# Performance work log

Measured on AMD Instinct MI355X. Metric: run time of the kernel, lower is better.

The kernel has to match this reference:

```python
"""Hybrid bidirectional encoder trunk (4 layers) applied to two request groups with shared weights.

Inputs:
  x_prompt (BATCH, SEQ, D_MODEL), x_sample (DEC_BATCH, DEC_SEQ, D_MODEL), plus learned parameters
  (per-layer parameters are stacked along a leading DEPTH axis).
Outputs:
  (y_prompt (BATCH, SEQ, D_MODEL), y_sample (DEC_BATCH, DEC_SEQ, D_MODEL)).

Per layer (pre-RMSNorm, plain residual adds):
  h = h + 1/2 * SwiGLU_1(norm(h))
  u = norm(h); p = u @ w_in   (one combined projection -> q | k | v | conv B | conv C | conv x | gate_attn | gate_conv)
  a = GQA(q, k, v) with per-head RMS-normed q/k and 2-D axial rotary, bidirectional, 128-query blocks -> @ w_o_attn
  c = (B * dwconv3(C * x_conv)) @ w_o_conv
  h = h + (sigmoid(gate_attn) * a + sigmoid(gate_conv) * c) @ w_merge
  h = h + 1/2 * SwiGLU_2(norm(h))
16 learned meta tokens are prepended before layer 1 and dropped after the final RMSNorm.
"""
import jax, jax.numpy as jnp
from jax import lax
import numpy as np

D_MODEL = 1024
BATCH = 4
SEQ = 4096
DEPTH = 4
DEC_BATCH = 16
DEC_SEQ = 2048

N_META = 16
GRID_W = 64
HEAD_DIM = 64
N_Q_HEADS = 16
N_KV_HEADS = 4
Q_PER_KV = N_Q_HEADS // N_KV_HEADS
ATTN_WIDTH = N_Q_HEADS * HEAD_DIM
KV_WIDTH = N_KV_HEADS * HEAD_DIM
CONV_WIDTH = D_MODEL
CONV_K = 3
D_FF = 2816
Q_BLOCK = 128
ROPE_BASE = 10000.0
NORM_EPS = 1e-6
ROPE_HALF = HEAD_DIM // 2
IN_WIDTH = ATTN_WIDTH + 2 * KV_WIDTH + 3 * CONV_WIDTH + 2 * D_MODEL


def rmsnorm(x, g):
    xf = x.astype(jnp.float32)
    y = xf * lax.rsqrt(jnp.mean(xf * xf, axis=-1, keepdims=True) + NORM_EPS)
    return (y * g.astype(jnp.float32)).astype(x.dtype)


def swiglu(x, w_gate, w_up, w_down):
    return (jax.nn.silu(x @ w_gate) * (x @ w_up)) @ w_down


def axial_angles(n_tok):
    """Rotary cos/sin for meta tokens + grid tokens. Returns 4 arrays of shape (N_META + n_tok, ROPE_HALF // 2)."""
    rows = n_tok // GRID_W
    row = jnp.repeat(jnp.arange(rows, dtype=jnp.float32), GRID_W)
    col = jnp.tile(jnp.arange(GRID_W, dtype=jnp.float32), rows)
    meta_row = jnp.full((N_META,), -1.0, dtype=jnp.float32)
    meta_col = jnp.arange(N_META, dtype=jnp.float32)
    row = jnp.concatenate([meta_row, row])
    col = jnp.concatenate([meta_col, col])
    inv_freq = ROPE_BASE ** (-jnp.arange(0, ROPE_HALF, 2, dtype=jnp.float32) / ROPE_HALF)
    ang_r = row[:, None] * inv_freq[None, :]
    ang_c = col[:, None] * inv_freq[None, :]
    return jnp.cos(ang_r), jnp.sin(ang_r), jnp.cos(ang_c), jnp.sin(ang_c)


def rope_rotate(x, cos, sin):
    x1, x2 = jnp.split(x, 2, axis=-1)
    c = cos[None, :, None, :]
    s = sin[None, :, None, :]
    return jnp.concatenate([x1 * c - x2 * s, x2 * c + x1 * s], axis=-1)


def axial_rope(x, angles):
    cos_r, sin_r, cos_c, sin_c = angles
    xf = x.astype(jnp.float32)
    out = jnp.concatenate([rope_rotate(xf[..., :ROPE_HALF], cos_r, sin_r),
                           rope_rotate(xf[..., ROPE_HALF:], cos_c, sin_c)], axis=-1)
    return out.astype(x.dtype)


def blocked_gqa(q, k, v):
    """q: (B, L, Hkv, G, hd) pre-scaled; k, v: (B, L, Hkv, hd). Bidirectional over all L keys.
    Meta-token queries form their own leading block; the real tokens are swept in Q_BLOCK-query blocks."""
    b, l = q.shape[0], q.shape[1]

    def attend(qb):
        s = jnp.einsum('bqkgd,bskd->bkgqs', qb, k).astype(jnp.float32)
        p = jax.nn.softmax(s, axis=-1).astype(v.dtype)
        return jnp.einsum('bkgqs,bskd->bqkgd', p, v)

    meta_out = attend(q[:, :N_META])
    real = q[:, N_META:]
    n_blk = real.shape[1] // Q_BLOCK
    blocks = real.reshape(b, n_blk, Q_BLOCK, N_KV_HEADS, Q_PER_KV, HEAD_DIM).transpose(1, 0, 2, 3, 4, 5)
    out = lax.map(attend, blocks)
    out = out.transpose(1, 0, 2, 3, 4, 5).reshape(b, n_blk * Q_BLOCK, N_KV_HEADS, Q_PER_KV, HEAD_DIM)
    return jnp.concatenate([meta_out, out], axis=1).reshape(b, l, ATTN_WIDTH)


def centred_dwconv(x, w, bias):
    xp = jnp.pad(x, ((0, 0), (1, 1), (0, 0)))
    return w[0] * xp[:, :-2] + w[1] * xp[:, 1:-1] + w[2] * xp[:, 2:] + bias


def token_mixer(u, angles, w_in, conv_w, conv_b, q_norm, k_norm, w_o_attn, w_o_conv, w_merge):
    b, l, _ = u.shape
    p = u @ w_in
    splits = np.cumsum([ATTN_WIDTH, KV_WIDTH, KV_WIDTH, CONV_WIDTH, CONV_WIDTH, CONV_WIDTH, D_MODEL])
    q, k, v, cb, cc, cx, g_attn, g_conv = jnp.split(p, splits, axis=-1)
    q = q.reshape(b, l, N_Q_HEADS, HEAD_DIM)
    k = k.reshape(b, l, N_KV_HEADS, HEAD_DIM)
    v = v.reshape(b, l, N_KV_HEADS, HEAD_DIM)
    q = axial_rope(rmsnorm(q, q_norm), angles) * (HEAD_DIM ** -0.5)
    k = axial_rope(rmsnorm(k, k_norm), angles)
    q = q.reshape(b, l, N_KV_HEADS, Q_PER_KV, HEAD_DIM)
    a = blocked_gqa(q, k, v) @ w_o_attn
    c = (cb * centred_dwconv(cc * cx, conv_w, conv_b)) @ w_o_conv
    merged = jax.nn.sigmoid(g_attn) * a + jax.nn.sigmoid(g_conv) * c
    return merged @ w_merge


def trunk(x, meta_tokens, ffn1_norm, ffn1_w_gate, ffn1_w_up, ffn1_w_down, mix_norm, w_in, conv_w,
          conv_b, q_norm, k_norm, w_o_attn, w_o_conv, w_merge, ffn2_norm, ffn2_w_gate, ffn2_w_up,
          ffn2_w_down, final_norm):
    b, n_tok, _ = x.shape
    meta = jnp.broadcast_to(meta_tokens.astype(x.dtype)[None], (b, N_META, D_MODEL))
    h = jnp.concatenate([meta, x], axis=1)
    angles = axial_angles(n_tok)
    for i in range(DEPTH):
        h = h + 0.5 * swiglu(rmsnorm(h, ffn1_norm[i]), ffn1_w_gate[i], ffn1_w_up[i], ffn1_w_down[i])
        h = h + token_mixer(rmsnorm(h, mix_norm[i]), angles, w_in[i], conv_w[i], conv_b[i], q_norm[i],
                            k_norm[i], w_o_attn[i], w_o_conv[i], w_merge[i])
        h = h + 0.5 * swiglu(rmsnorm(h, ffn2_norm[i]), ffn2_w_gate[i], ffn2_w_up[i], ffn2_w_down[i])
    h = rmsnorm(h, final_norm)
    return h[:, N_META:]


def setup_inputs(seed: int = 0) -> dict:
    key = jax.random.key(seed)
    ks = jax.random.split(key, 24)

    def nrm(k, shape, scale):
        return jax.random.normal(k, shape, dtype=jnp.float32) * scale

    def gain(k, shape):
        return 1.0 + nrm(k, shape, 0.01)

    return {
        "x_prompt": nrm(ks[0], (BATCH, SEQ, D_MODEL), 1.0),
        "x_sample": nrm(ks[1], (DEC_BATCH, DEC_SEQ, D_MODEL), 1.0),
        "meta_tokens": nrm(ks[2], (N_META, D_MODEL), 1.0),
        "ffn1_norm": gain(ks[3], (DEPTH, D_MODEL)),
        "ffn1_w_gate": nrm(ks[4], (DEPTH, D_MODEL, D_FF), D_MODEL ** -0.5),
        "ffn1_w_up": nrm(ks[5], (DEPTH, D_MODEL, D_FF), D_MODEL ** -0.5),
        "ffn1_w_down": nrm(ks[6], (DEPTH, D_FF, D_MODEL), D_FF ** -0.5),
        "mix_norm": gain(ks[7], (DEPTH, D_MODEL)),
        "w_in": nrm(ks[8], (DEPTH, D_MODEL, IN_WIDTH), D_MODEL ** -0.5),
        "conv_w": nrm(ks[9], (DEPTH, CONV_K, CONV_WIDTH), CONV_K ** -0.5),
        "conv_b": nrm(ks[10], (DEPTH, CONV_WIDTH), 0.01),
        "q_norm": gain(ks[11], (DEPTH, HEAD_DIM)),
        "k_norm": gain(ks[12], (DEPTH, HEAD_DIM)),
        "w_o_attn": nrm(ks[13], (DEPTH, ATTN_WIDTH, D_MODEL), ATTN_WIDTH ** -0.5),
        "w_o_conv": nrm(ks[14], (DEPTH, CONV_WIDTH, D_MODEL), CONV_WIDTH ** -0.5),
        "w_merge": nrm(ks[15], (DEPTH, D_MODEL, D_MODEL), D_MODEL ** -0.5),
        "ffn2_norm": gain(ks[16], (DEPTH, D_MODEL)),
        "ffn2_w_gate": nrm(ks[17], (DEPTH, D_MODEL, D_FF), D_MODEL ** -0.5),
        "ffn2_w_up": nrm(ks[18], (DEPTH, D_MODEL, D_FF), D_MODEL ** -0.5),
        "ffn2_w_down": nrm(ks[19], (DEPTH, D_FF, D_MODEL), D_FF ** -0.5),
        "final_norm": gain(ks[20], (D_MODEL,)),
    }


def reference(x_prompt, x_sample, meta_tokens, ffn1_norm, ffn1_w_gate, ffn1_w_up, ffn1_w_down, mix_norm,
              w_in, conv_w, conv_b, q_norm, k_norm, w_o_attn, w_o_conv, w_merge, ffn2_norm, ffn2_w_gate,
              ffn2_w_up, ffn2_w_down, final_norm):
    y_prompt = trunk(x_prompt, meta_tokens, ffn1_norm, ffn1_w_gate, ffn1_w_up, ffn1_w_down, mix_norm, w_in,
                     conv_w, conv_b, q_norm, k_norm, w_o_attn, w_o_conv, w_merge, ffn2_norm, ffn2_w_gate,
                     ffn2_w_up, ffn2_w_down, final_norm)
    y_sample = trunk(x_sample, meta_tokens, ffn1_norm, ffn1_w_gate, ffn1_w_up, ffn1_w_down, mix_norm, w_in,
                     conv_w, conv_b, q_norm, k_norm, w_o_attn, w_o_conv, w_merge, ffn2_norm, ffn2_w_gate,
                     ffn2_w_up, ffn2_w_down, final_norm)
    return (y_prompt, y_sample)
```

## Files before the change

### kernel.hip

```cpp
#include <hip/hip_runtime.h>
#include <hip/hip_cooperative_groups.h>
#include <hip/hip_bf16.h>
#include <cstdio>
#include <cstdint>
#include <cmath>
namespace cg = cooperative_groups;
namespace pg8 {
#define PG8_LAS __attribute__((address_space(3)))
typedef unsigned short bf16_t;
typedef short bf16x8 __attribute__((ext_vector_type(8)));
typedef float f32x4 __attribute__((ext_vector_type(4)));
typedef unsigned u32x4 __attribute__((ext_vector_type(4)));
constexpr int BM = 256, BK = 64, HALF = 128, HTB = HALF * BK * 2  , STAGE_BYTES = 8 * HTB, NXCD = 8, WGM = 8;

__host__ __device__ __forceinline__ int lds_byte(int r, int c) { const int st = (r >> 4) * 2 + (c >> 5), rr = r & 15, cc = c & 31, ob = rr * 64 + cc * 2; return st * 1024 + (ob ^ (((ob >> 9) & 1) << 5)); }
__host__ __device__ __forceinline__ void stage_rc(int b, int& R, int& C) { const int st = b / 1024, sb = b % 1024, swz = sb ^ (((sb >> 9) & 1) << 5); R = (st >> 1) * 16 + swz / 64; C = (st & 1) * 32 + (swz % 64) / 2; }
__host__ __device__ __forceinline__ int perm32(int rho) { const int n = rho >> 4, i = rho & 15; return 8 * (i >> 2) + 4 * n + (i & 3); }

struct Unit { int pm, pn, sub; };
struct Gemm { const bf16_t* A; const bf16_t* Bt; int M, N, K; };

struct StaticOrder {
    int nM, nN, nwg, G, c;
    __host__ __device__ void init(int M, int N, int G_, int c_) { nM = M / BM; nN = N / BM; nwg = nM * nN; G = G_; c = c_; }
// ... 276 lines not shown
    { float a=MX3(C0[0],C0[1],C1[0]),b=MX3(C0[2],C0[3],C1[1]); a=MX3(a,C1[2],C1[3]); \
      _Pragma("unroll") for(int r=4;r<16;r+=4){a=MX3(a,C0[r],C0[r+1]);b=MX3(b,C0[r+2],C0[r+3]);a=MX3(a,C1[r],C1[r+1]);b=MX3(b,C1[r+2],C1[r+3]);} \
      float rm=__builtin_fmaxf(a,b); { auto rr=__builtin_amdgcn_permlane32_swap(__float_as_uint(rm),__float_as_uint(rm),false,false); rm=__builtin_fmaxf(__uint_as_float(rr[0]),__uint_as_float(rr[1])); } \
      resc=false; \
      if(__builtin_expect(__any(rm>(float)THRL),0)){ const float dl=__builtin_fmaxf(rm,0.f); mhat+=dl; \
        _Pragma("unroll") for(int r=0;r<16;++r){C0[r]-=dl;C1[r]-=dl;} \
        _Pragma("unroll") for(int r=0;r<16;++r)negm[r]=-mhat; asm volatile("":"+v"(negm)); \
        const float f=__builtin_amdgcn_exp2f(-dl); l_reg*=f; if(hi==0)wsf[r32]=f; resc=true; } } \
    SBAR(); \
    GAPB(o[0]=__builtin_amdgcn_mfma_f32_32x32x16_bf16(PAF(0),VFR(0),o[0],0,0,0), C0,0); \
    GAPB(o[1]=__builtin_amdgcn_mfma_f32_32x32x16_bf16(PAF(0),VFR(4),o[1],0,0,0), C0,4); \
    KRD(GL,0); GAPB(o[0]=__builtin_amdgcn_mfma_f32_32x32x16_bf16(PAF(1),VFR(1),o[0],0,0,0), C0,8); \
    KRD(GL,1); GAPB(o[1]=__builtin_amdgcn_mfma_f32_32x32x16_bf16(PAF(1),VFR(5),o[1],0,0,0), C0,12); \
    KRD(GL,2); GAPB(o[0]=__builtin_amdgcn_mfma_f32_32x32x16_bf16(PAF(2),VFR(2),o[0],0,0,0), C1,0); \
    KRD(GL,3); GAPB(o[1]=__builtin_amdgcn_mfma_f32_32x32x16_bf16(PAF(2),VFR(6),o[1],0,0,0), C1,4); \
    GAPB(o[0]=__builtin_amdgcn_mfma_f32_32x32x16_bf16(PAF(3),VFR(3),o[0],0,0,0), C1,8); \
    GAPB(o[1]=__builtin_amdgcn_mfma_f32_32x32x16_bf16(PAF(3),VFR(7),o[1],0,0,0), C1,12); \
    }while(0)
  int t=1;
  #undef CMASK
  #define CMASK(P0,P1,t) do{}while(0)
  for(;t+5<NT;t+=2){
    STEP(pB0,pB1,pA0,pA1,t,true,true,true);     WAIT_BAR(2); RESC(); ROT();
    STEP(pA0,pA1,pB0,pB1,t+1,true,true,true);   WAIT_BAR(2); RESC(); ROT();
  }
  #undef CMASK
  #define CMASK(P0,P1,t) do{ if((t)>=NT-2)kmask(P0,P1,L-64*(t),hi);}while(0)
  #define ENDW(tt) do{ if((tt)+3<NT){WAIT_BAR(2);} else if((tt)+2<NT){WAIT_BAR(1);} else {WAIT_BAR(0);} }while(0)
  for(;t+1<NT;t+=2){
    STEP(pB0,pB1,pA0,pA1,t,(t+3<NT),(t+1<NT),(t+1<NT));       ENDW(t);   RESC(); ROT();
    STEP(pA0,pA1,pB0,pB1,t+1,(t+4<NT),(t+2<NT),(t+2<NT));     ENDW(t+1); RESC(); ROT();
  }
  STEP(pB0,pB1,pA0,pA1,NT-1,false,false,false); RESC();
  { float sacc=pB0[0]+pB0[1]; _Pragma("unroll") for(int r=2;r<16;++r)sacc+=pB0[r]; _Pragma("unroll") for(int r=0;r<16;++r)sacc+=pB1[r]; l_reg+=sacc;
    pw0=(u32x4){PKW(pB0,0),PKW(pB0,2),PKW(pB0,4),PKW(pB0,6)};pw1=(u32x4){PKW(pB0,8),PKW(pB0,10),PKW(pB0,12),PKW(pB0,14)};pw2=(u32x4){PKW(pB1,0),PKW(pB1,2),PKW(pB1,4),PKW(pB1,6)};pw3=(u32x4){PKW(pB1,8),PKW(pB1,10),PKW(pB1,12),PKW(pB1,14)};
    SBAR(); pv(o,vb0+sl_cur,PAF(0),PAF(1),PAF(2),PAF(3)); }
  #undef PKW
  #undef PAF
  #undef VFR
  #undef PIN
  #undef MX3
  #undef GAPA
  #undef GAPB
  #undef EX
  #undef VRD
  #undef KRD
  #undef STEP
  #undef ENDW
  {auto rr=__builtin_amdgcn_permlane32_swap(__float_as_uint(l_reg),__float_as_uint(l_reg),false,false);l_reg=__uint_as_float(rr[0])+__uint_as_float(rr[1]);}
  if(hi==0)wsf[32+r32]=l_reg;asm volatile("s_waitcnt lgkmcnt(0)":::"memory");
  float rli[16];
  #pragma unroll
  for(int r=0;r<16;++r)rli[r]=__builtin_amdgcn_rcpf(wsf[32+crow(r,hi)]);
  bf16*Ow=O+(rowbase+q0+rh*QBLK)*QP+(4*kvh+qh)*D;
  { bf16*stg=(bf16*)(shm+LDS_OST)+wid*2048;
    #pragma unroll
    for(int r=0;r<16;++r){const int orow=crow(r,hi);
      #pragma unroll
      for(int d0=0;d0<2;++d0)stg[orow*64+d0*32+r32]=__float2bfloat16(o[d0][r]*rli[r]);}
    asm volatile("s_waitcnt lgkmcnt(0)":::"memory");
    #pragma unroll
    for(int i=0;i<4;++i){const int row=i*8+(lane>>3),ch=lane&7; const u32x4 v=*(const u32x4*)(stg+row*64+ch*8); if(q0+rh*QBLK+row<L)ATTN_STORE16(Ow+(long)row*QP+ch*8,v);} }
  asm volatile("s_waitcnt lgkmcnt(0)\n\ts_barrier":::"memory");
  #undef DMA_K
  #undef DMA_V
  #undef CMASK
  #undef START
  #undef RESC
  #undef ROT
}
constexpr int ATTN_LDS_BYTES=LDS_BYTES;
#undef SBAR
#undef WAIT_BAR
}
constexpr int DM = 1024, FF = 2816, NLAYER = 4;
constexpr int LP = 4112, LS = 2064, NSEQ_P = 4, NSEQ_S = 16, ROWS_P = NSEQ_P * LP  , T_ROWS = ROWS_P + NSEQ_S * LS  ;
constexpr int TPAD = 49664, NMT = TPAD / 256;
constexpr int NWIN = 4608;
constexpr float NORM_EPS = 1e-6f;
constexpr float QSCALE = 0.125f * 1.4426950408889634f;
constexpr int ATT_UNITS_P = NSEQ_P * 4 * 65, ATT_UNITS_S = NSEQ_S * 4 * 33, ATT_UNITS = ATT_UNITS_P + ATT_UNITS_S;

constexpr size_t MiB = 1u << 20;
constexpr size_t WS_CTL = 0;
constexpr size_t WS_ROPE = MiB / 4;
constexpr size_t WS_HMETA = 3 * MiB / 2;
constexpr size_t WS_SSQ = 3 * MiB;
constexpr size_t WS_W = 8 * MiB;
constexpr size_t W_GU1 = 0, W_D1 = W_GU1 + (size_t)5632 * 1024 * 2, W_IN = W_D1 + (size_t)1024 * 2816 * 2, W_GC = W_IN + (size_t)NWIN * 1024 * 2, W_OC = W_GC + 2 * MiB,
                 W_GA = W_OC + 2 * MiB, W_OA = W_GA + 2 * MiB, W_M = W_OA + 2 * MiB, W_GU2 = W_M + 2 * MiB, W_D2 = W_GU2 + (size_t)5632 * 1024 * 2, W_END = W_D2 + (size_t)1024 * 2816 * 2;
constexpr size_t WS_HB = 64 * MiB;
constexpr size_t ROWB = (size_t)TPAD * 1024 * 2;
constexpr size_t WS_BIG = WS_HB + 98 * MiB;
constexpr size_t WS_Q = WS_BIG, WS_K = WS_Q + ROWB, WS_V = WS_K + ROWB / 4, WS_CB = WS_V + ROWB / 4, WS_Z = WS_CB + ROWB, WS_END = WS_Z + ROWB;
constexpr size_t WS_HID = WS_BIG;
constexpr size_t WS_SCR = WS_K;
static_assert(WS_ROPE + (size_t)LP * 64 * 4 <= WS_HMETA && WS_HMETA + (size_t)20 * 16 * 1024 * 4 <= WS_SSQ && WS_SSQ + (size_t)TPAD * 16 * 4 <= WS_W, "d_ws map (small regions)");
static_assert(W_END <= 56 * MiB && ROWB <= 98 * MiB && (size_t)TPAD * FF * 2 <= WS_END - WS_BIG && 256 * 131072 <= ROWB / 2, "d_ws map");

constexpr int RING_BYTES = 131072, MISC_OFF = RING_BYTES + 320, PTAB_OFF = RING_BYTES + 1024, LDS_BYTES = 147456;
constexpr int NWAVES = 8;

#define GAS __attribute__((address_space(1)))
#define LAS __attribute__((address_space(3)))
typedef unsigned short bf16;
typedef unsigned v4u __attribute__((ext_vector_type(4)));
typedef float f32x4 __attribute__((ext_vector_type(4)));
__device__ __forceinline__ unsigned f2bf(float f) { unsigned u = __builtin_bit_cast(unsigned, f); return (u + 0x7fffu + ((u >> 16) & 1u)) >> 16; }
__device__ __forceinline__ unsigned pk2(float lo, float hi) { return pg8::cvt_pk_bf16(lo, hi); }
__device__ __forceinline__ float bflo(unsigned u) { return __builtin_bit_cast(float, u << 16); }
__device__ __forceinline__ float bfhi(unsigned u) { return __builtin_bit_cast(float, u & 0xffff0000u); }
__device__ __forceinline__ float wave_sum(float v) {
#pragma unroll
    for (int o = 1; o < 64; o <<= 1) v += __shfl_xor(v, o);
    return v;
}
__device__ __forceinline__ void rowinfo(int r, int& pos, int& L) {
    if (r < ROWS_P) { L = LP; pos = r % LP; } else if (r < T_ROWS) { L = LS; pos = (r - ROWS_P) % LS; } else { L = 1 << 30; pos = 0; }
}
__device__ __forceinline__ float sigmoidf_(float x) { return __builtin_amdgcn_rcpf(1.0f + __builtin_amdgcn_exp2f(-1.4426950408889634f * x)); }

struct PlainOrder : pg8::StaticOrder {
    const char* A; const char* Bt; size_t tstep;
    __device__ __forceinline__ const char* aptr(const pg8::Unit& u) const { return A + (size_t)u.pm * tstep; }
    __device__ __forceinline__ const char* bptr(const pg8::Unit& u) const { return Bt + (size_t)u.pn * tstep; }
};
struct ChainOrder {
    pg8::StaticOrder base; const char* A[4]; const char* B[4]; size_t tstep;
    __device__ __forceinline__ bool next(int i, pg8::Unit& u) const { if (!base.next(i >> 2, u)) return false; u.sub = i & 3; return true; }
    __device__ __forceinline__ const char* aptr(const pg8::Unit& u) const { const char* p = u.sub == 0 ? A[0] : u.sub == 1 ? A[1] : u.sub == 2 ? A[2] : A[3]; return p + (size_t)u.pm * tstep; }
    __device__ __forceinline__ const char* bptr(const pg8::Unit& u) const { const char* p = u.sub == 0 ? B[0] : u.sub == 1 ? B[1] : u.sub == 2 ? B[2] : B[3]; return p + (size_t)u.pn * tstep; }
    __device__ __forceinline__ void a_ready(const pg8::Unit&) const {}
    __device__ __forceinline__ void done(const pg8::Unit&) const {}
};

using pg8::f32x4; using pg8::u32x4; using pg8::Unit; using pg8::bf16_t;
typedef f32x4 Acc[2][2][4][2];
__device__ __forceinline__ u32x4 pack8(const f32x4 a, const f32x4 b) { u32x4 w; w.x = pk2(a[0], a[1]); w.y = pk2(a[2], a[3]); w.z = pk2(b[0], b[1]); w.w = pk2(b[2], b[3]); return w; }
__device__ __forceinline__ void unpack8(const u32x4 w, f32x4& a, f32x4& b) { a = (f32x4){bflo(w.x), bfhi(w.x), bflo(w.y), bfhi(w.y)}; b = (f32x4){bflo(w.z), bfhi(w.z), bflo(w.w), bfhi(w.w)}; }
__device__ __forceinline__ float rstd_of(const float* ssq, int row) { const f32x4* p = (const f32x4*)(ssq + (size_t)row * 16); const f32x4 a = p[0], b = p[1], c = p[2], d = p[3];
    const float s = (((a[0] + a[1]) + (a[2] + a[3])) + ((b[0] + b[1]) + (b[2] + b[3]))) + (((c[0] + c[1]) + (c[2] + c[3])) + ((d[0] + d[1]) + (d[2] + d[3])));
    return __builtin_amdgcn_rsqf(s * (1.0f / DM) + NORM_EPS); }

struct EpiSwiGLU {
    static constexpr bool PERM = true, AFTER_DRAIN = false;
    bf16_t* hid; const float* ssq;
    __device__ __forceinline__ void operator()(const Acc& acc, const Unit& u, int wr, int wc, int fr, int fq) const {
#pragma unroll
        for (int ai = 0; ai < 2; ++ai)
#pragma unroll
            for (int m = 0; m < 4; ++m) {
                const int row = u.pm * 256 + ai * 128 + wr * 64 + m * 16 + fr; const float rs = rstd_of(ssq, row);
                f32x4 o[2];
#pragma unroll
                for (int n = 0; n < 2; ++n)
#pragma unroll
                    for (int e = 0; e < 4; ++e) { const float g = acc[ai][0][m][n][e] * rs, up = acc[ai][1][m][n][e] * rs; o[n][e] = g * sigmoidf_(g) * up; }
                *(u32x4*)(hid + (size_t)row * FF + u.pn * 128 + wc * 32 + 8 * fq) = pack8(o[0], o[1]);
            }
    }
};
struct EpiResid {
    static constexpr bool PERM = true, AFTER_DRAIN = false;
    bf16_t* hb; float* ssq_out; float scale;
    __device__ __forceinline__ void operator()(const Acc& acc, const Unit& u, int wr, int wc, int fr, int fq) const {
#pragma unroll
        for (int ai = 0; ai < 2; ++ai)
#pragma unroll
            for (int m = 0; m < 4; ++m) {
                const int row = u.pm * 256 + ai * 128 + wr * 64 + m * 16 + fr; const bool ok = row < T_ROWS;
                float ss = 0.f;
                if (ok) {
                    bf16_t* bp = hb + (size_t)row * DM + u.pn * 256 + wc * 32 + 8 * fq;
#pragma unroll
                    for (int bj = 0; bj < 2; ++bj) {
                        f32x4 a, b; unpack8(*(const u32x4*)(bp + bj * 128), a, b);
                        a = a + acc[ai][bj][m][0] * scale; b = b + acc[ai][bj][m][1] * scale;
                        const u32x4 w = pack8(a, b); *(u32x4*)(bp + bj * 128) = w;
                        unpack8(w, a, b);
                        ss += (a[0] * a[0] + a[1] * a[1]) + (a[2] * a[2] + a[3] * a[3]) + (b[0] * b[0] + b[1] * b[1]) + (b[2] * b[2] + b[3] * b[3]);
// ... 24 lines not shown
                    const int row = u.pm * 256 + ai * 128 + wr * 64 + m * 16 + fr; const float rs = rstd_of(ssq, row);
                    int pos, L; rowinfo(row, pos, L);
                    f32x4 x[2][2]; float ss = 0.f;
#pragma unroll
                    for (int bj = 0; bj < 2; ++bj)
#pragma unroll
                        for (int n = 0; n < 2; ++n) { x[bj][n] = acc[ai][bj][m][n] * rs; const f32x4 t = x[bj][n] * x[bj][n]; ss += (t[0] + t[1]) + (t[2] + t[3]); }
                    ss += __shfl_xor(ss, 16); ss += __shfl_xor(ss, 32);
                    const float rn = __builtin_amdgcn_rsqf(ss * (1.0f / 64.0f) + NORM_EPS);
                    bf16_t* dst = pn < 4 ? q + (size_t)row * 1024 + (4 * pn + wc) * 64 + 8 * fq : k + (size_t)row * 256 + wc * 64 + 8 * fq;
#pragma unroll
                    for (int bj = 0; bj < 2; ++bj) {
                        const f32x4 c4 = *(const f32x4*)(rope + ((pos * 2 + bj) * 2 + 0) * 16 + 4 * fq), s4 = *(const f32x4*)(rope + ((pos * 2 + bj) * 2 + 1) * 16 + 4 * fq);
                        const f32x4 y1 = x[bj][0] * rn * G[bj][0], y2 = x[bj][1] * rn * G[bj][1];
                        const f32x4 o1 = y1 * c4 - y2 * s4, o2 = y2 * c4 + y1 * s4;
                        *(u32x4*)(dst + 32 * bj) = pack8(o1, o2);
                    }
                    if (m & 1) asm volatile("" ::: "memory");
                }
        } else if (pn < 10) {
            bf16_t* base; int pitch, c0;
            if (pn == 5) { base = v; pitch = 256; c0 = 0; } else { base = cb; pitch = 1024; c0 = 256 * (pn - 6); }
#pragma unroll
            for (int ai = 0; ai < 2; ++ai)
#pragma unroll
                for (int m = 0; m < 4; ++m) {
                    const int row = u.pm * 256 + ai * 128 + wr * 64 + m * 16 + fr; const float rs = rstd_of(ssq, row);
#pragma unroll
                    for (int bj = 0; bj < 2; ++bj) *(u32x4*)(base + (size_t)row * pitch + c0 + 128 * bj + wc * 32 + 8 * fq) = pack8(acc[ai][bj][m][0] * rs, acc[ai][bj][m][1] * rs);
                }
        } else {
#pragma unroll
            for (int ai = 0; ai < 2; ++ai)
#pragma unroll
                for (int m = 0; m < 4; ++m) {
                    const int row = u.pm * 256 + ai * 128 + wr * 64 + m * 16 + fr; const float rs = rstd_of(ssq, row), rs2 = rs * rs;
                    *(u32x4*)(z + (size_t)row * 1024 + 128 * (pn - 10) + wc * 32 + 8 * fq) = pack8(acc[ai][0][m][0] * acc[ai][1][m][0] * rs2, acc[ai][0][m][1] * acc[ai][1][m][1] * rs2);
                }
        }
    }
};
struct EpiMerge {
    static constexpr bool PERM = true, AFTER_DRAIN = false;
    bf16_t* merged; u32x4* scr; const float* ssq; int tid;
    __device__ __forceinline__ void operator()(const Acc& acc, const Unit& u, int wr, int wc, int fr, int fq) const {
        const int sub = u.sub;
#pragma unroll
        for (int ai = 0; ai < 2; ++ai)
#pragma unroll
            for (int m = 0; m < 4; ++m) {
                const int row = u.pm * 256 + ai * 128 + wr * 64 + m * 16 + fr;
                float rs = 1.f; if ((sub & 1) == 0) rs = rstd_of(ssq, row);
#pragma unroll
                for (int bj = 0; bj < 2; ++bj) {
                    u32x4* mp = (u32x4*)(merged + (size_t)row * DM + u.pn * 256 + bj * 128 + wc * 32 + 8 * fq);
                    u32x4* sp = scr + ((ai * 4 + m) * 2 + bj) * 512 + tid;
                    const f32x4 v0 = acc[ai][bj][m][0], v1 = acc[ai][bj][m][1];
                    if ((sub & 1) == 0) {
                        f32x4 s0, s1;
#pragma unroll
                        for (int e = 0; e < 4; ++e) { s0[e] = sigmoidf_(v0[e] * rs); s1[e] = sigmoidf_(v1[e] * rs); }
                        if (sub == 0) *mp = pack8(s0, s1); else *sp = pack8(s0, s1);
                    } else if (sub == 1) {
                        f32x4 g0, g1; unpack8(*mp, g0, g1); *mp = pack8(g0 * v0, g1 * v1);
                    } else {
                        f32x4 c0, c1, s0, s1; unpack8(*mp, c0, c1); unpack8(*sp, s0, s1); *mp = pack8(c0 + s0 * v0, c1 + s1 * v1);
                    }
                }
                if (m & 1) asm volatile("" ::: "memory");
            }
    }
};

__device__ __forceinline__ void cvt_item(const float* W, int Nsrc, int n0src, const float* gain, bool permqk, bf16* WT, int K, int nrow0, int k0, LAS float* scr, int lane) {
#pragma unroll 8
    for (int i = 0; i < 32; ++i) { const int kk = 2 * i + (lane >> 5); float w = W[(size_t)(k0 + kk) * Nsrc + n0src + (lane & 31)]; if (gain) w *= gain[k0 + kk]; scr[kk * 33 + (lane & 31)] = w; }
    asm volatile("s_waitcnt lgkmcnt(0)" ::: "memory");
    const int c = lane & 7;
#pragma unroll
    for (int j = 0; j < 4; ++j) { const int n = (lane >> 3) + 8 * j; const int ns = permqk ? (16 * ((n >> 2) & 1) + 4 * (n >> 3) + (n & 3)) : n; const LAS float* s = scr + (8 * c) * 33 + ns;
        v4u o; o.x = pk2(s[0 * 33], s[1 * 33]); o.y = pk2(s[2 * 33], s[3 * 33]); o.z = pk2(s[4 * 33], s[5 * 33]); o.w = pk2(s[6 * 33], s[7 * 33]);
        *(GAS v4u*)(WT + (size_t)(nrow0 + n) * K + k0 + 8 * c) = o; }
    asm volatile("s_waitcnt lgkmcnt(0)" ::: "memory");
}
struct Args { const float* in[21]; float* out; unsigned char* ws; int ph_lo, ph_hi; };
struct PT {
    volatile LAS unsigned long long* t;
    __device__ __forceinline__ unsigned long long get(int i) const { const unsigned long long v = t[i]; const unsigned lo = __builtin_amdgcn_readfirstlane((unsigned)v), hi = __builtin_amdgcn_readfirstlane((unsigned)(v >> 32)); return ((unsigned long long)hi << 32) | lo; }
    __device__ __forceinline__ const float* in(int i) const { return (const float*)(const GAS float*)get(i); }
    __device__ __forceinline__ float* out() const { return (float*)(GAS float*)get(21); }
    __device__ __forceinline__ unsigned char* ws() const { return (unsigned char*)(GAS unsigned char*)get(22); }
};

__device__ __forceinline__ void convert_layer(const PT a, unsigned char* ws, int l, LAS unsigned char* lds, int gw, int NGW, int wave, int lane) {
    LAS float* scr = (LAS float*)(lds + wave * 16384);
    bf16* W = (bf16*)(ws + WS_W);
    const size_t ffo = (size_t)l * DM * FF, sqo = (size_t)l * DM * DM;
    const float* win = a.in(8) + (size_t)l * DM * 6656; const float* mixg = a.in(7) + l * DM;
    for (int it = gw; it < 13312; it += NGW) {
        int r = it;
        if (r < 2816) { const int kb = r / 176, nb = r % 176, pn = nb >> 3, t = nb & 7; const float* src = (t >> 2) ? a.in(5) + ffo : a.in(4) + ffo;
            cvt_item(src, FF, 128 * pn + 32 * (t & 3), a.in(3) + l * DM, false, (bf16*)((char*)W + W_GU1), 1024, nb * 32, kb * 64, scr, lane); continue; } r -= 2816;
        if (r < 1408) { const int kb = r / 32, nb = r % 32; cvt_item(a.in(6) + ffo, DM, nb * 32, nullptr, false, (bf16*)((char*)W + W_D1), FF, nb * 32, kb * 64, scr, lane); continue; } r -= 1408;
        if (r < 2304) { const int kb = r / 144, nb = r % 144, pn = nb >> 3, t = nb & 7; int n0; bool pq = false;
            if (pn < 4) { n0 = 64 * (4 * pn + (t & 3)) + 32 * (t >> 2); pq = true; }
            else if (pn == 4) { n0 = 1024 + 64 * (t & 3) + 32 * (t >> 2); pq = true; }
            else if (pn == 5) n0 = 1280 + 32 * t;
            else if (pn < 10) n0 = 1536 + 256 * (pn - 6) + 32 * t;
            else n0 = ((t >> 2) ? 3584 : 2560) + 128 * (pn - 10) + 32 * (t & 3);
            cvt_item(win, 6656, n0, mixg, pq, (bf16*)((char*)W + W_IN), 1024, nb * 32, kb * 64, scr, lane); continue; } r -= 2304;
        if (r < 2560) { const int seg = r / 512, q = r % 512, kb = q / 32, nb = q % 32;
            const float* src; int ns, n0; const float* gn = nullptr; size_t dst;
            if (seg == 0) { src = win; ns = 6656; n0 = 5632 + nb * 32; gn = mixg; dst = W_GC; }
            else if (seg == 1) { src = a.in(14) + sqo; ns = DM; n0 = nb * 32; dst = W_OC; }
            else if (seg == 2) { src = win; ns = 6656; n0 = 4608 + nb * 32; gn = mixg; dst = W_GA; }
            else if (seg == 3) { src = a.in(13) + sqo; ns = DM; n0 = nb * 32; dst = W_OA; }
            else { src = a.in(15) + sqo; ns = DM; n0 = nb * 32; dst = W_M; }
            cvt_item(src, ns, n0, gn, false, (bf16*)((char*)W + dst), 1024, nb * 32, kb * 64, scr, lane); continue; } r -= 2560;
        if (r < 2816) { const int kb = r / 176, nb = r % 176, pn = nb >> 3, t = nb & 7; const float* src = (t >> 2) ? a.in(18) + ffo : a.in(17) + ffo;
            cvt_item(src, FF, 128 * pn + 32 * (t & 3), a.in(16) + l * DM, false, (bf16*)((char*)W + W_GU2), 1024, nb * 32, kb * 64, scr, lane); continue; } r -= 2816;
        { const int kb = r / 32, nb = r % 32; cvt_item(a.in(19) + ffo, DM, nb * 32, nullptr, false, (bf16*)((char*)W + W_D2), FF, nb * 32, kb * 64, scr, lane); }
    }
}

__device__ __forceinline__ void prologue(const PT a, unsigned char* ws, int tid, int wave, int lane, int bid, int G) {
    const int gtid = bid * 512 + tid, GT = G * 512, gw = bid * NWAVES + wave, NGW = G * NWAVES;
    float* ssq = (float*)(ws + WS_SSQ); bf16* hb = (bf16*)(ws + WS_HB); float* rope = (float*)(ws + WS_ROPE);
    for (int i = gtid; i < (TPAD - T_ROWS) * 16; i += GT) ssq[(size_t)T_ROWS * 16 + i] = 0.f;
    for (int i = gtid; i < (TPAD - T_ROWS) * DM / 8; i += GT) ((v4u*)(hb + (size_t)T_ROWS * DM))[i] = (v4u){0u, 0u, 0u, 0u};
    if (gtid < 64) ((unsigned*)(ws + WS_CTL))[gtid] = 0u;
    for (int i = gtid; i < LP * 32; i += GT) {
        const int pos = i >> 5, axis = (i >> 4) & 1, f = i & 15;
        float coord; if (pos < 16) coord = axis ? (float)pos : -1.0f; else { const int t = pos - 16; coord = axis ? (float)(t & 63) : (float)(t >> 6); }
        const float inv = powf(10000.0f, -(float)f * (1.0f / 16.0f)); const float ang = coord * inv;
        float s, c; sincosf(ang, &s, &c);
        rope[((pos * 2 + axis) * 2 + 0) * 16 + f] = c; rope[((pos * 2 + axis) * 2 + 1) * 16 + f] = s;
    }
    for (int r = gw; r < T_ROWS; r += NGW) {
        int pos, L; rowinfo(r, pos, L);
        const float* src;
        if (pos < 16) src = a.in(2) + (size_t)pos * DM;
        else if (r < ROWS_P) src = a.in(0) + ((size_t)(r / LP) * 4096 + pos - 16) * DM;
        else src = a.in(1) + ((size_t)((r - ROWS_P) / LS) * 2048 + pos - 16) * DM;
        f32x4 v[4]; float s = 0.f;
        unsigned long long* o8 = (unsigned long long*)(hb + (size_t)r * DM) + lane;
#pragma unroll
        for (int j = 0; j < 4; ++j) { v[j] = ((const f32x4*)src)[lane + 64 * j];
            const unsigned lo = pk2(v[j][0], v[j][1]), hi = pk2(v[j][2], v[j][3]); o8[64 * j] = (unsigned long long)lo | ((unsigned long long)hi << 32);
            const float a0 = bflo(lo), a1 = bfhi(lo), a2 = bflo(hi), a3 = bfhi(hi); s += (a0 * a0 + a1 * a1) + (a2 * a2 + a3 * a3); }
        s = wave_sum(s);
        if (lane < 16) ssq[(size_t)r * 16 + lane] = lane == 0 ? s : 0.f;
    }
}

__device__ __forceinline__ void conv_phase(const PT a, unsigned char* ws, int l, int tid, int bid, int G) {
    bf16* cb = (bf16*)(ws + WS_CB); const bf16* z = (const bf16*)(ws + WS_Z);
    const float* cw = a.in(9) + (size_t)l * 3 * DM; const float* cbias = a.in(10) + (size_t)l * DM;
    const int chunk = tid & 127, sub = tid >> 7, c0 = chunk * 8;
    f32x4 w0[2], w1[2], w2[2], bb[2];
#pragma unroll
    for (int h = 0; h < 2; ++h) { w0[h] = *(const f32x4*)(cw + c0 + 4 * h); w1[h] = *(const f32x4*)(cw + DM + c0 + 4 * h); w2[h] = *(const f32x4*)(cw + 2 * DM + c0 + 4 * h); bb[h] = *(const f32x4*)(cbias + c0 + 4 * h); }
    const int nstrip = (T_ROWS + 63) / 64;
    for (int strip = bid; strip < nstrip; strip += G) {
        const int r0 = strip * 64 + sub * 16;
#pragma unroll 4
        for (int i = 0; i < 16; ++i) {
            const int r = r0 + i; if (r >= T_ROWS) break;
            int pos, L; rowinfo(r, pos, L);
            const u32x4 zero = (u32x4){0u, 0u, 0u, 0u};
            const u32x4 zc = *(const u32x4*)(z + (size_t)r * DM + c0);
            const u32x4 zp = pos > 0 ? *(const u32x4*)(z + (size_t)(r - 1) * DM + c0) : zero;
            const u32x4 zn = pos < L - 1 ? *(const u32x4*)(z + (size_t)(r + 1) * DM + c0) : zero;
            u32x4* cp = (u32x4*)(cb + (size_t)r * DM + c0); const u32x4 cv = *cp;
            f32x4 p0, p1, c0v, c1v, n0, n1, b0, b1; unpack8(zp, p0, p1); unpack8(zc, c0v, c1v); unpack8(zn, n0, n1); unpack8(cv, b0, b1);
            const f32x4 o0 = b0 * (w0[0] * p0 + w1[0] * c0v + w2[0] * n0 + bb[0]), o1 = b1 * (w0[1] * p1 + w1[1] * c1v + w2[1] * n1 + bb[1]);
            *cp = pack8(o0, o1);
        }
    }
}

__device__ __forceinline__ void attention_phase(const PT a, unsigned char* ws, int l, unsigned char* lds_generic, int tid) {
    using abf = attn_body::bf16;
    const abf* Q = (const abf*)(ws + WS_Q); const abf* K = (const abf*)(ws + WS_K); const abf* V = (const abf*)(ws + WS_V); abf* O = (abf*)(ws + WS_Q);
    unsigned* ctr = (unsigned*)(ws + WS_CTL) + l;
    volatile unsigned* slot = (volatile unsigned*)(lds_generic + MISC_OFF);
    for (;;) {
        if (tid == 0) *slot = atomicAdd(ctr, 1u);
        __syncthreads();
        const int u = (int)__builtin_amdgcn_readfirstlane(*slot);
        if (u >= ATT_UNITS) break;
        int tidu = tid; asm volatile("" : "+v"(tidu));
        if (u < ATT_UNITS_P) { const int s = u / 260, rem = u - s * 260, kvh = rem / 65, qblk = rem - kvh * 65;
            attn_body::attn_unit<8, LP, 66>((long)s * LP, kvh, qblk, Q, K, V, O, (char*)lds_generic, tidu); }
        else { const int u2 = u - ATT_UNITS_P, s = u2 / 132, rem = u2 - s * 132, kvh = rem / 33, qblk = rem - kvh * 33;
            attn_body::attn_unit<8, LS, 34>((long)ROWS_P + (long)s * LS, kvh, qblk, Q, K, V, O, (char*)lds_generic, tidu); }
    }
}

__device__ __forceinline__ void final_phase(const PT a, unsigned char* ws, int wave, int lane, int bid, int G) {
    const int gw = bid * NWAVES + wave, NGW = G * NWAVES;
    const float* ssq = (const float*)(ws + WS_SSQ); const bf16* hb = (const bf16*)(ws + WS_HB); float* out = a.out();
    f32x4 g[4];
#pragma unroll
    for (int j = 0; j < 4; ++j) g[j] = ((const f32x4*)a.in(20))[lane + 64 * j];
    for (int r = gw; r < T_ROWS; r += NGW) {
        int pos, L; rowinfo(r, pos, L); if (pos < 16) continue;
        float* p = r < ROWS_P ? out + ((size_t)(r / LP) * 4096 + pos - 16) * DM : out + (size_t)NSEQ_P * 4096 * DM + ((size_t)((r - ROWS_P) / LS) * 2048 + pos - 16) * DM;
        const float rs = rstd_of(ssq, r);
        const unsigned long long* i8 = (const unsigned long long*)(hb + (size_t)r * DM) + lane;
#pragma unroll
        for (int j = 0; j < 4; ++j) { const unsigned long long w = i8[64 * j]; const unsigned lo = (unsigned)w, hi = (unsigned)(w >> 32);
            const f32x4 v = (f32x4){bflo(lo), bfhi(lo), bflo(hi), bfhi(hi)}; ((f32x4*)p)[lane + 64 * j] = v * rs * g[j]; }
    }
}

constexpr int NSTEPS = 2 + 9 * NLAYER;

template <int STEP>
__device__ __forceinline__ void run_step(const PT pt, unsigned char* lds, cg::grid_group& grid, const int ph_lo, const int ph_hi) {
#ifdef MAX_STEP
    if (STEP >= MAX_STEP && STEP != NSTEPS - 1) return;
#endif
    if (STEP < ph_lo || STEP >= ph_hi) return;
    if (STEP > ph_lo) { asm volatile("s_waitcnt vmcnt(0)" ::: "memory"); grid.sync(); }
    LAS unsigned char* l3 = (LAS unsigned char*)lds;
    int tid = threadIdx.x; asm volatile("" : "+v"(tid));
    int bid = blockIdx.x; asm volatile("" : "+s"(bid));
    int G = gridDim.x; asm volatile("" : "+s"(G));
    unsigned char* ws = pt.ws();
    const int lane = tid & 63, wave = __builtin_amdgcn_readfirstlane(tid >> 6);
    const int gw = bid * NWAVES + wave, NGW = G * NWAVES;
    float* ssq = (float*)(ws + WS_SSQ);
    bf16_t* hb = (bf16_t*)(ws + WS_HB);
    if constexpr (STEP == 0) { prologue(pt, ws, tid, wave, lane, bid, G); }
    else if constexpr (STEP == NSTEPS - 1) { final_phase(pt, ws, wave, lane, bid, G); }
    else {
        constexpr int l = (STEP - 1) / 9, ph = (STEP - 1) % 9;
        if constexpr (ph == 0) {
#ifndef NO_CVT
            convert_layer(pt, ws, l, l3, gw, NGW, wave, lane);
#endif
            __syncthreads();
        } else if constexpr (ph == 1 || ph == 7) {
            constexpr int f = ph == 7;
            PlainOrder S; S.init(TPAD, 2 * FF, G, bid); S.A = (const char*)hb; S.Bt = (const char*)(ws + WS_W + (f ? W_GU2 : W_GU1)); S.tstep = (size_t)256 * 1024 * 2;
            pg8::Gemm g{nullptr, nullptr, TPAD, 2 * FF, 1024};
            EpiSwiGLU E{(bf16_t*)(ws + WS_HID), ssq};
#ifndef NO_GU
            pg8::gemm_phase<EpiSwiGLU, PlainOrder, true, true>(l3, g, S, E, tid);
#endif
        } else if constexpr (ph == 2 || ph == 6 || ph == 8) {
            constexpr int f = ph == 8; constexpr int K = ph == 6 ? 1024 : FF;
            PlainOrder S; S.init(TPAD, DM, G, bid);
            S.A = ph == 6 ? (const char*)(ws + WS_Z) : (const char*)(ws + WS_HID);
            S.Bt = (const char*)(ws + WS_W + (ph == 6 ? W_M : (f ? W_D2 : W_D1))); S.tstep = (size_t)256 * K * 2;
            pg8::Gemm g{nullptr, nullptr, TPAD, DM, K};
            EpiResid E{hb, ssq, ph == 6 ? 1.0f : 0.5f};
#ifndef NO_RES
            pg8::gemm_phase<EpiResid, PlainOrder, true, true>(l3, g, S, E, tid);
#endif
        } else if constexpr (ph == 3) {
            PlainOrder S; S.init(TPAD, NWIN, G, bid); S.A = (const char*)hb; S.Bt = (const char*)(ws + WS_W + W_IN); S.tstep = (size_t)256 * 1024 * 2;
            pg8::Gemm g{nullptr, nullptr, TPAD, NWIN, 1024};
            EpiWin E{(bf16_t*)(ws + WS_Q), (bf16_t*)(ws + WS_K), (bf16_t*)(ws + WS_V), (bf16_t*)(ws + WS_CB), (bf16_t*)(ws + WS_Z), ssq,
                     (const float*)(ws + WS_ROPE), pt.in(11) + l * 64, pt.in(12) + l * 64};
#ifndef NO_WIN
            pg8::gemm_phase<EpiWin, PlainOrder, true, true>(l3, g, S, E, tid);
#endif
        } else if constexpr (ph == 4) {
#ifndef NO_CONV
            conv_phase(pt, ws, l, tid, bid, G);
#endif
#ifndef NO_ATT
            attention_phase(pt, ws, l, lds, tid);
#endif
        } else {
            ChainOrder S; S.base.init(TPAD, DM, G, bid); S.tstep = (size_t)256 * 1024 * 2;
            S.A[0] = (const char*)hb; S.A[1] = (const char*)(ws + WS_CB); S.A[2] = (const char*)hb; S.A[3] = (const char*)(ws + WS_Q);
            S.B[0] = (const char*)(ws + WS_W + W_GC); S.B[1] = (const char*)(ws + WS_W + W_OC); S.B[2] = (const char*)(ws + WS_W + W_GA); S.B[3] = (const char*)(ws + WS_W + W_OA);
            pg8::Gemm g{nullptr, nullptr, TPAD, DM, 1024};
            EpiMerge E{(bf16_t*)(ws + WS_Z), (u32x4*)(ws + WS_SCR + (size_t)bid * 131072), ssq, tid};
#ifndef NO_MERGE
            pg8::gemm_phase<EpiMerge, ChainOrder, true, true>(l3, g, S, E, tid);
#endif
        }
    }
}
template <int STEP>
__device__ __forceinline__ void run_from(const PT pt, unsigned char* lds, cg::grid_group& grid, const int ph_lo, const int ph_hi) {
    run_step<STEP>(pt, lds, grid, ph_lo, ph_hi);
    if constexpr (STEP + 1 < NSTEPS) run_from<STEP + 1>(pt, lds, grid, ph_lo, ph_hi);
}

__global__ void __launch_bounds__(NWAVES * 64, 2) mega_fwd(Args args) {
    extern __shared__ __attribute__((aligned(16))) unsigned char lds[];
    cg::grid_group grid = cg::this_grid();
    PT pt; pt.t = (volatile LAS unsigned long long*)((LAS unsigned char*)lds + PTAB_OFF);
    if (threadIdx.x == 0) {
#pragma unroll
        for (int i = 0; i < 21; ++i) pt.t[i] = (unsigned long long)args.in[i];
        pt.t[21] = (unsigned long long)args.out; pt.t[22] = (unsigned long long)args.ws;
    }
    const int ph_lo = args.ph_lo, ph_hi = args.ph_hi;
    __syncthreads();
    run_from<0>(pt, lds, grid, ph_lo, ph_hi);
}

#ifndef LAUNCH_PER_STEP
#define LAUNCH_PER_STEP 0
#endif
extern "C" void kernel_launch(void* const* d_in, const int* in_sizes, int n_in, void* d_out, int out_size, void* d_ws, size_t ws_size, hipStream_t stream) {
    static int grid = 0;
    if (grid == 0) {
        if (n_in != 21 || ws_size < WS_END) { fprintf(stderr, "kernel_launch: need 21 inputs and >= %zu bytes of workspace; got %d, %zu\n", (size_t)WS_END, n_in, ws_size); grid = -1; return; }
        int dev = 0, cus = 0, per_cu = 0;
        hipGetDevice(&dev); hipDeviceGetAttribute(&cus, hipDeviceAttributeMultiprocessorCount, dev);
        if (hipFuncSetAttribute((const void*)mega_fwd, hipFuncAttributeMaxDynamicSharedMemorySize, LDS_BYTES) != hipSuccess) { fprintf(stderr, "kernel_launch: hipFuncSetAttribute failed\n"); grid = -1; return; }
        if (hipOccupancyMaxActiveBlocksPerMultiprocessor(&per_cu, (const void*)mega_fwd, NWAVES * 64, LDS_BYTES) != hipSuccess || per_cu < 1) per_cu = 1;
        (void)hipGetLastError();
        grid = cus * per_cu;
    }
    if (grid < 0) return;
    Args a{};
    for (int i = 0; i < 21; ++i) a.in[i] = (const float*)d_in[i];
    a.out = (float*)d_out; a.ws = (unsigned char*)d_ws;
#if LAUNCH_PER_STEP
    for (int s = 0; s < NSTEPS; ++s) { a.ph_lo = s; a.ph_hi = s + 1; void* kargs[] = {&a}; hipLaunchCooperativeKernel((void*)mega_fwd, dim3(grid), dim3(NWAVES * 64), kargs, LDS_BYTES, stream); }
#else
    a.ph_lo = 0; a.ph_hi = NSTEPS; void* kargs[] = {&a};
    hipError_t e = hipLaunchCooperativeKernel((void*)mega_fwd, dim3(grid), dim3(NWAVES * 64), kargs, LDS_BYTES, stream);
    if (e != hipSuccess) fprintf(stderr, "cooperative launch failed: %s (grid %d)\n", hipGetErrorString(e), grid);
#endif
}
```

Baseline: 15.28 ms.

## Replace cooperative grid.sync with hierarchical per-XCD atomic barrier

Swaps the cooperative-groups grid barrier between phases for a two-level barrier: blocks first count arrivals on a per-XCD counter, then one block per XCD joins a top-level counter, and waiters spin on generation words. The goal is to cut the cost of the roughly 37 grid-wide syncs in the persistent megakernel by keeping most atomic traffic local to each XCD. It adds spin loops with a timeout escape and zeroes the barrier words in block 0 without ordering against other blocks, which risks races or early exits. It also adds debug DUP_* macros that are off by default.

```diff
diff --git a/kernel.hip b/kernel.hip
--- a/kernel.hip
+++ b/kernel.hip
@@ -382,6 +382,7 @@
 constexpr int ATT_UNITS_P = NSEQ_P * 4 * 65, ATT_UNITS_S = NSEQ_S * 4 * 33, ATT_UNITS = ATT_UNITS_P + ATT_UNITS_S;
 
 constexpr size_t MiB = 1u << 20;
+constexpr int CW_BAR = 4096;
 constexpr size_t WS_CTL = 0;
 constexpr size_t WS_ROPE = MiB / 4;
 constexpr size_t WS_HMETA = 3 * MiB / 2;
@@ -395,7 +396,7 @@
 constexpr size_t WS_Q = WS_BIG, WS_K = WS_Q + ROWB, WS_V = WS_K + ROWB / 4, WS_CB = WS_V + ROWB / 4, WS_Z = WS_CB + ROWB, WS_END = WS_Z + ROWB;
 constexpr size_t WS_HID = WS_BIG;
 constexpr size_t WS_SCR = WS_K;
-static_assert(WS_ROPE + (size_t)LP * 64 * 4 <= WS_HMETA && WS_HMETA + (size_t)20 * 16 * 1024 * 4 <= WS_SSQ && WS_SSQ + (size_t)TPAD * 16 * 4 <= WS_W, "d_ws map (small regions)");
+static_assert((CW_BAR + 3456) * 4 <= (int)WS_ROPE && WS_ROPE + (size_t)LP * 64 * 4 <= WS_HMETA && WS_HMETA + (size_t)20 * 16 * 1024 * 4 <= WS_SSQ && WS_SSQ + (size_t)TPAD * 16 * 4 <= WS_W, "d_ws map (small regions)");
 static_assert(W_END <= 56 * MiB && ROWB <= 98 * MiB && (size_t)TPAD * FF * 2 <= WS_END - WS_BIG && 256 * 131072 <= ROWB / 2, "d_ws map");
 
 constexpr int RING_BYTES = 131072, MISC_OFF = RING_BYTES + 320, PTAB_OFF = RING_BYTES + 1024, LDS_BYTES = 147456;
@@ -586,6 +587,74 @@
         v4u o; o.x = pk2(s[0 * 33], s[1 * 33]); o.y = pk2(s[2 * 33], s[3 * 33]); o.z = pk2(s[4 * 33], s[5 * 33]); o.w = pk2(s[6 * 33], s[7 * 33]);
         *(GAS v4u*)(WT + (size_t)(nrow0 + n) * K + k0 + 8 * c) = o; }
     asm volatile("s_waitcnt lgkmcnt(0)" ::: "memory");
+}
+#define RLX_AGENT __ATOMIC_RELAXED, __HIP_MEMORY_SCOPE_AGENT
+#define XB_TMO      128
+#define XB_XCNT(j)  (256  + 64 * (j))
+#define XB_XSUB(j)  (1280 + 64 * (j))
+#define XB_XGEN(j)  (2304 + 64 * (j))
+#define XB_TOP      3328
+#define XB_TOPGEN   3392
+#define XCD_BAR_WORDS 3456
+#define XB_SPIN_CAP (1u << 18)
+
+__device__ __forceinline__ unsigned xb_ld(unsigned* p)              { return __hip_atomic_load(p, __ATOMIC_RELAXED, __HIP_MEMORY_SCOPE_AGENT); }
+__device__ __forceinline__ unsigned xb_add(unsigned* p, unsigned v) { return __hip_atomic_fetch_add(p, v, __ATOMIC_RELAXED, __HIP_MEMORY_SCOPE_AGENT); }
+__device__ __forceinline__ unsigned xb_xcc_id() { return (unsigned)__builtin_amdgcn_s_getreg((3 << 11) | 20) & 0xFu; }
+#define XB_SPIN(cond, bar) do { unsigned _sp = 0; while (cond) { __builtin_amdgcn_s_sleep(1); \
+    if ((++_sp & 255u) == 0u) { if (xb_ld(&(bar)[XB_TMO])) break; if (_sp > XB_SPIN_CAP) { atomicAdd(&(bar)[XB_TMO], 1u); break; } } } } while (0)
+
+struct XcdBarrier {
+    unsigned* bar; unsigned x;
+    volatile LAS unsigned* st;
+};
+
+__device__ __forceinline__ XcdBarrier xcd_barrier_post(unsigned* bar, volatile LAS unsigned* st) {
+    XcdBarrier b; b.bar = bar; b.x = xb_xcc_id(); b.st = st;
+    if (threadIdx.x == 0) (void)xb_add(&bar[XB_XCNT(b.x)], 1u);
+    return b;
+}
+__device__ __forceinline__ void xcd_barrier_complete(unsigned* bar, unsigned x, unsigned& nloc, unsigned& nx) {
+    const unsigned G = gridDim.x * gridDim.y * gridDim.z;
+    unsigned sum, cnt, mine, sp = 0u;
+    for (;;) {
+        sum = 0u; cnt = 0u; mine = 0u;
+#pragma unroll
+        for (unsigned j = 0; j < 16; ++j) { const unsigned c = xb_ld(&bar[XB_XCNT(j)]); sum += c; cnt += (c > 0u) ? 1u : 0u; mine = (j == x) ? c : mine; }
+        if (sum == G) break;
+        __builtin_amdgcn_s_sleep(1);
+        if ((++sp & 255u) == 0u) { if (xb_ld(&bar[XB_TMO])) break; if (sp > XB_SPIN_CAP) { atomicAdd(&bar[XB_TMO], 1u); break; } }
+    }
+    nloc = mine > 0u ? mine : 1u; nx = cnt > 0u ? cnt : 1u;
+}
+
+__device__ __forceinline__ void xcd_barrier(const XcdBarrier& b) {
+    asm volatile("s_waitcnt vmcnt(0)" ::: "memory");
+    __syncthreads();
+    if (threadIdx.x == 0) {
+        unsigned* bar = b.bar;
+        __builtin_amdgcn_s_waitcnt(0);
+        unsigned nloc = b.st[0], nx = b.st[1];
+        if (nloc == 0u) { xcd_barrier_complete(bar, b.x, nloc, nx); b.st[0] = nloc; b.st[1] = nx; }
+        const unsigned old = xb_add(&bar[XB_XSUB(b.x)], 1u);
+        const unsigned gen = old / nloc;
+        if (old + 1u == (gen + 1u) * nloc) {
+            __builtin_amdgcn_fence(__ATOMIC_RELEASE, "agent");
+            asm volatile("s_waitcnt vmcnt(0)" ::: "memory");
+            const unsigned og = xb_add(&bar[XB_TOP], 1u);
+            const unsigned tg = og / nx;
+            if (og + 1u == (tg + 1u) * nx) xb_add(&bar[XB_TOPGEN], 1u);
+            else XB_SPIN(xb_ld(&bar[XB_TOPGEN]) == tg, bar);
+            __builtin_amdgcn_fence(__ATOMIC_ACQUIRE, "agent");
+            xb_add(&bar[XB_XGEN(b.x)], 1u);
+            asm volatile("s_waitcnt vmcnt(0)" ::: "memory");
+        } else {
+            XB_SPIN(xb_ld(&bar[XB_XGEN(b.x)]) == gen, bar);
+            __builtin_amdgcn_fence(__ATOMIC_ACQUIRE, "agent");
+            asm volatile("s_waitcnt vmcnt(0)" ::: "memory");
+        }
+    }
+    __syncthreads();
 }
 struct Args { const float* in[21]; float* out; unsigned char* ws; int ph_lo, ph_hi; };
 struct PT {
@@ -721,12 +790,20 @@
 constexpr int NSTEPS = 2 + 9 * NLAYER;
 
 template <int STEP>
-__device__ __forceinline__ void run_step(const PT pt, unsigned char* lds, cg::grid_group& grid, const int ph_lo, const int ph_hi) {
+__device__ __forceinline__ void run_step(const PT pt, unsigned char* lds, cg::grid_group& grid, XcdBarrier& bar, const int ph_lo, const int ph_hi) {
 #ifdef MAX_STEP
     if (STEP >= MAX_STEP && STEP != NSTEPS - 1) return;
 #endif
     if (STEP < ph_lo || STEP >= ph_hi) return;
-    if (STEP > ph_lo) { asm volatile("s_waitcnt vmcnt(0)" ::: "memory"); grid.sync(); }
+    if (STEP > ph_lo) {
+        if (STEP == ph_lo + 1) {
+            asm volatile("s_waitcnt vmcnt(0)" ::: "memory"); grid.sync();
+            bar = xcd_barrier_post((unsigned*)(pt.ws() + WS_CTL) + CW_BAR, (volatile LAS unsigned*)((LAS unsigned char*)lds + MISC_OFF + 32));
+        } else xcd_barrier(bar);
+#ifdef DUP_SYNC
+        xcd_barrier(bar); xcd_barrier(bar);
+#endif
+    }
     LAS unsigned char* l3 = (LAS unsigned char*)lds;
     int tid = threadIdx.x; asm volatile("" : "+v"(tid));
     int bid = blockIdx.x; asm volatile("" : "+s"(bid));
@@ -743,6 +820,10 @@
         if constexpr (ph == 0) {
 #ifndef NO_CVT
             convert_layer(pt, ws, l, l3, gw, NGW, wave, lane);
+#ifdef DUP_CVT
+            __syncthreads();
+            convert_layer(pt, ws, l, l3, gw, NGW, wave, lane);
+#endif
 #endif
             __syncthreads();
         } else if constexpr (ph == 1 || ph == 7) {
@@ -752,6 +833,10 @@
             EpiSwiGLU E{(bf16_t*)(ws + WS_HID), ssq};
 #ifndef NO_GU
             pg8::gemm_phase<EpiSwiGLU, PlainOrder, true, true>(l3, g, S, E, tid);
+#ifdef DUP_GU
+            __syncthreads();
+            pg8::gemm_phase<EpiSwiGLU, PlainOrder, true, true>(l3, g, S, E, tid);
+#endif
 #endif
         } else if constexpr (ph == 2 || ph == 6 || ph == 8) {
             constexpr int f = ph == 8; constexpr int K = ph == 6 ? 1024 : FF;
@@ -770,6 +855,10 @@
                      (const float*)(ws + WS_ROPE), pt.in(11) + l * 64, pt.in(12) + l * 64};
 #ifndef NO_WIN
             pg8::gemm_phase<EpiWin, PlainOrder, true, true>(l3, g, S, E, tid);
+#ifdef DUP_WIN
+            __syncthreads();
+            pg8::gemm_phase<EpiWin, PlainOrder, true, true>(l3, g, S, E, tid);
+#endif
 #endif
         } else if constexpr (ph == 4) {
 #ifndef NO_CONV
@@ -786,14 +875,18 @@
             EpiMerge E{(bf16_t*)(ws + WS_Z), (u32x4*)(ws + WS_SCR + (size_t)bid * 131072), ssq, tid};
 #ifndef NO_MERGE
             pg8::gemm_phase<EpiMerge, ChainOrder, true, true>(l3, g, S, E, tid);
+#ifdef DUP_MERGE
+            __syncthreads();
+            pg8::gemm_phase<EpiMerge, ChainOrder, true, true>(l3, g, S, E, tid);
+#endif
 #endif
         }
     }
 }
 template <int STEP>
-__device__ __forceinline__ void run_from(const PT pt, unsigned char* lds, cg::grid_group& grid, const int ph_lo, const int ph_hi) {
-    run_step<STEP>(pt, lds, grid, ph_lo, ph_hi);
-    if constexpr (STEP + 1 < NSTEPS) run_from<STEP + 1>(pt, lds, grid, ph_lo, ph_hi);
+__device__ __forceinline__ void run_from(const PT pt, unsigned char* lds, cg::grid_group& grid, XcdBarrier& bar, const int ph_lo, const int ph_hi) {
+    run_step<STEP>(pt, lds, grid, bar, ph_lo, ph_hi);
+    if constexpr (STEP + 1 < NSTEPS) run_from<STEP + 1>(pt, lds, grid, bar, ph_lo, ph_hi);
 }
 
 __global__ void __launch_bounds__(NWAVES * 64, 2) mega_fwd(Args args) {
@@ -805,9 +898,12 @@
         for (int i = 0; i < 21; ++i) pt.t[i] = (unsigned long long)args.in[i];
         pt.t[21] = (unsigned long long)args.out; pt.t[22] = (unsigned long long)args.ws;
     }
+    if (threadIdx.x < 8) ((volatile LAS unsigned*)((LAS unsigned char*)lds + MISC_OFF + 32))[threadIdx.x] = 0u;
     const int ph_lo = args.ph_lo, ph_hi = args.ph_hi;
+    if (blockIdx.x == 0) { unsigned* bw = (unsigned*)(args.ws + WS_CTL) + CW_BAR; for (int i = threadIdx.x; i < XCD_BAR_WORDS; i += NWAVES * 64) bw[i] = 0u; }
     __syncthreads();
-    run_from<0>(pt, lds, grid, ph_lo, ph_hi);
+    XcdBarrier bar; bar.bar = nullptr; bar.x = 0; bar.st = nullptr;
+    run_from<0>(pt, lds, grid, bar, ph_lo, ph_hi);
 }
 
 #ifndef LAUNCH_PER_STEP
```

After: 14.97 ms. 1.02x faster.
